# Kernel tuning notes

Measured on AMD Instinct MI355X. Metric: run time of the kernel, lower is better.

## Reference

```python
"""Hybrid diffusion / flow-matching backbone over latent tokens: 4 interleaved layers.

Layer i uses token mixer (i mod 2): even layers a bidirectional Griffin recurrent block (RG-LRU),
odd layers 2-D neighbourhood attention. Each layer is followed by a squared-ReLU MLP. Every sub-layer
is pre-RMSNorm with adaLN shift/scale/gate from SiLU(c) (latent) or SiLU(c_ctx) (context prefix).
Context tokens pass through the same weights but read only context; latent tokens read context + latent.

Inputs:  x (BATCH, SEQ, D_MODEL), c (BATCH, D_MODEL), ctx (BATCH, CTX_LEN, D_MODEL), c_ctx (D_MODEL,)
         plus per-layer parameters (see setup_inputs).
Output:  latent stream (BATCH, SEQ, D_MODEL) after a final RMSNorm.
"""
import jax, jax.numpy as jnp
from jax import lax

D_MODEL = 2048
BATCH = 4
SEQ = 2048
DEPTH = 4

GRID_W = 64
CTX_LEN = 256
N_MIXERS = 2
N_HEADS = 16
HEAD_DIM = D_MODEL // N_HEADS
WIN_ROWS_MAX = 8
WIN_COLS = 16
LRU_BLOCK = 256
LRU_WIDTH = -(-4 * D_MODEL // (3 * LRU_BLOCK)) * LRU_BLOCK
N_LRU_BLOCKS = LRU_WIDTH // LRU_BLOCK
CONV_WIDTH = 4
LRU_C = 8.0
D_FF = 4 * D_MODEL
N_MOD = 6
EPS = 1e-6
N_LRU_LAYERS = (DEPTH + 1) // 2
N_NA_LAYERS = DEPTH // 2


def _rmsnorm(x, g):
    xf = x.astype(jnp.float32)
    xf = xf * lax.rsqrt(jnp.mean(xf * xf, axis=-1, keepdims=True) + EPS)
    return xf.astype(x.dtype) * g


def _modulate(h, shift, scale):
    return h * (1.0 + scale) + shift


def _sq_relu_mlp(h, w1, w2):
    return jnp.square(jax.nn.relu(h @ w1)) @ w2


def _centred_dwconv(u, w, b):
    left = CONV_WIDTH // 2
    right = CONV_WIDTH - 1 - left
    y = lax.conv_general_dilated(u, w[:, None, :].astype(u.dtype), window_strides=(1,),
                                 padding=[(left, right)], dimension_numbers=('NWC', 'WIO', 'NWC'),
                                 feature_group_count=u.shape[-1])
    return y + b


def _block_diag(u, w, b):
    bsz, length, _ = u.shape
    ub = u.reshape(bsz, length, N_LRU_BLOCKS, LRU_BLOCK)
    return (jnp.einsum('blnj,njk->blnk', ub, w) + b).reshape(bsz, length, LRU_WIDTH)


def _rglru_coeffs(u, lam, w_a, b_a, w_x, b_x):
    uf = u.astype(jnp.float32)
    r = jax.nn.sigmoid(_block_diag(uf, w_a.astype(jnp.float32), b_a.astype(jnp.float32)))
    i_g = jax.nn.sigmoid(_block_diag(uf, w_x.astype(jnp.float32), b_x.astype(jnp.float32)))
    log_a = -LRU_C * r * jax.nn.softplus(-lam.astype(jnp.float32))
    a = jnp.exp(log_a)
    b = jnp.sqrt(-jnp.expm1(2.0 * log_a)) * (i_g * uf)
    return a, b


def _linear_scan(a, b, h0):
    def combine(l, r):
        return (l[0] * r[0], r[0] * l[1] + r[1])
    a_cum, h = lax.associative_scan(combine, (a, b), axis=1)
    return h + a_cum * h0[:, None, :]


def _flip(t, direction):
    return t[:, ::-1] if direction == 1 else t


def _rglru_mixer(h, hc, w_in, conv_w, conv_b, lam, w_a, b_a, w_x, b_x, w_out, need_ctx):
    gate, u = jnp.split(h @ w_in, 2, axis=-1)
    if need_ctx:
        gate_c, u_c = jnp.split(hc @ w_in, 2, axis=-1)
    else:
        u_c = hc @ w_in[:, LRU_WIDTH:]
    u = _centred_dwconv(u, conv_w, conv_b)
    u_c = _centred_dwconv(u_c, conv_w, conv_b)
    ys, ys_c = [], []
    for d in range(2):
        a_c, b_c = _rglru_coeffs(_flip(u_c, d), lam[d], w_a[d], b_a[d], w_x[d], b_x[d])
        h_c = _linear_scan(a_c, b_c, jnp.zeros_like(a_c[:, 0]))
        a_l, b_l = _rglru_coeffs(_flip(u, d), lam[d], w_a[d], b_a[d], w_x[d], b_x[d])
        h_l = _linear_scan(a_l, b_l, h_c[:, -1])
        ys.append(_flip(h_l, d))
        if need_ctx:
            ys_c.append(_flip(h_c, d))
    y = (ys[0] + ys[1]).astype(h.dtype)
    out = (jax.nn.gelu(gate) * y) @ w_out
    out_c = None
    if need_ctx:
        y_c = (ys_c[0] + ys_c[1]).astype(hc.dtype)
        out_c = (jax.nn.gelu(gate_c) * y_c) @ w_out
    return out, out_c


def _na_mixer(h, hc, w_qkv, rpb, w_o, need_ctx):
    bsz, length, _ = h.shape
    rows = length // GRID_W
    kh = min(WIN_ROWS_MAX, rows)
    scale = HEAD_DIM ** -0.5
    q, k, v = jnp.split(h @ w_qkv, 3, axis=-1)
    q = q.reshape(bsz, rows, GRID_W, N_HEADS, HEAD_DIM)
    k = k.reshape(bsz, rows, GRID_W, N_HEADS, HEAD_DIM)
    v = v.reshape(bsz, rows, GRID_W, N_HEADS, HEAD_DIM)
    if need_ctx:
        qc, kc, vc = jnp.split(hc @ w_qkv, 3, axis=-1)
        qc = qc.reshape(bsz, CTX_LEN, N_HEADS, HEAD_DIM)
    else:
        kc, vc = jnp.split(hc @ w_qkv[:, D_MODEL:], 2, axis=-1)
    kc = kc.reshape(bsz, CTX_LEN, N_HEADS, HEAD_DIM)
    vc = vc.reshape(bsz, CTX_LEN, N_HEADS, HEAD_DIM)

    cols = jnp.arange(GRID_W)
    col_start = jnp.clip(cols - WIN_COLS // 2, 0, GRID_W - WIN_COLS)
    col_idx = col_start[:, None] + jnp.arange(WIN_COLS)[None, :]
    col_off = col_idx - cols[:, None] + (WIN_COLS - 1)
    bias_cols = rpb[:, :, col_off].astype(jnp.float32)

    def row_block(r):
        rs = jnp.clip(r - kh // 2, 0, rows - kh)
        q_r = lax.dynamic_index_in_dim(q, r, axis=1, keepdims=False)
        k_win = lax.dynamic_slice_in_dim(k, rs, kh, axis=1)[:, :, col_idx]
        v_win = lax.dynamic_slice_in_dim(v, rs, kh, axis=1)[:, :, col_idx]
        row_off = rs + jnp.arange(kh) - r + (WIN_ROWS_MAX - 1)
        bias = jnp.transpose(bias_cols[:, row_off], (0, 2, 1, 3))
        s_loc = jnp.einsum('bwhd,bawkhd->bhwak', q_r, k_win).astype(jnp.float32) * scale + bias[None]
        s_ctx = jnp.einsum('bwhd,bchd->bhwc', q_r, kc).astype(jnp.float32) * scale
        s = jnp.concatenate([s_loc.reshape(bsz, N_HEADS, GRID_W, kh * WIN_COLS), s_ctx], axis=-1)
        p = jax.nn.softmax(s, axis=-1).astype(v.dtype)
        p_loc = p[..., :kh * WIN_COLS].reshape(bsz, N_HEADS, GRID_W, kh, WIN_COLS)
        p_ctx = p[..., kh * WIN_COLS:]
        return (jnp.einsum('bhwak,bawkhd->bwhd', p_loc, v_win)
                + jnp.einsum('bhwc,bchd->bwhd', p_ctx, vc))

    o = lax.map(row_block, jnp.arange(rows))
    o = jnp.transpose(o, (1, 0, 2, 3, 4)).reshape(bsz, length, D_MODEL)
    out = o @ w_o
    out_c = None
    if need_ctx:
        s_c = jnp.einsum('bqhd,bkhd->bhqk', qc, kc).astype(jnp.float32) * scale
        p_c = jax.nn.softmax(s_c, axis=-1).astype(vc.dtype)
        o_c = jnp.einsum('bhqk,bkhd->bqhd', p_c, vc).reshape(bsz, CTX_LEN, D_MODEL)
        out_c = o_c @ w_o
    return out, out_c


def setup_inputs(seed: int = 0) -> dict:
    key = jax.random.key(seed)
    ks = jax.random.split(key, 24)
    f32 = jnp.float32
    nrm = lambda k, shape, s: jax.random.normal(k, shape, f32) * s
    u = jax.random.uniform(ks[12], (N_LRU_LAYERS, 2, LRU_WIDTH), f32, minval=0.9, maxval=0.999)
    s_lam = u ** (1.0 / LRU_C)
    lru_lambda = jnp.log(s_lam) - jnp.log1p(-s_lam)
    return {
        'x': nrm(ks[0], (BATCH, SEQ, D_MODEL), 1.0),
        'c': nrm(ks[1], (BATCH, D_MODEL), 1.0),
        'ctx': nrm(ks[2], (BATCH, CTX_LEN, D_MODEL), 1.0),
        'c_ctx': nrm(ks[3], (D_MODEL,), 1.0),
        'ada_w': nrm(ks[4], (DEPTH, D_MODEL, N_MOD * D_MODEL), 0.5 * D_MODEL ** -0.5),
        'ada_b': nrm(ks[5], (DEPTH, N_MOD * D_MODEL), 0.02),
        'norm1_g': 1.0 + nrm(ks[6], (DEPTH, D_MODEL), 0.02),
        'norm2_g': 1.0 + nrm(ks[7], (DEPTH, D_MODEL), 0.02),
        'mlp_w1': nrm(ks[8], (DEPTH, D_MODEL, D_FF), D_MODEL ** -0.5),
        'mlp_w2': nrm(ks[9], (DEPTH, D_FF, D_MODEL), D_FF ** -0.5),
        'lru_w_in': nrm(ks[10], (N_LRU_LAYERS, D_MODEL, 2 * LRU_WIDTH), D_MODEL ** -0.5),
        'lru_conv_w': nrm(ks[11], (N_LRU_LAYERS, CONV_WIDTH, LRU_WIDTH), CONV_WIDTH ** -0.5),
        'lru_conv_b': nrm(ks[13], (N_LRU_LAYERS, LRU_WIDTH), 0.02),
        'lru_lambda': lru_lambda,
        'lru_wa': nrm(ks[14], (N_LRU_LAYERS, 2, N_LRU_BLOCKS, LRU_BLOCK, LRU_BLOCK), LRU_BLOCK ** -0.5),
        'lru_ba': nrm(ks[15], (N_LRU_LAYERS, 2, N_LRU_BLOCKS, LRU_BLOCK), 0.02),
        'lru_wx': nrm(ks[16], (N_LRU_LAYERS, 2, N_LRU_BLOCKS, LRU_BLOCK, LRU_BLOCK), LRU_BLOCK ** -0.5),
        'lru_bx': nrm(ks[17], (N_LRU_LAYERS, 2, N_LRU_BLOCKS, LRU_BLOCK), 0.02),
        'lru_w_out': nrm(ks[18], (N_LRU_LAYERS, LRU_WIDTH, D_MODEL), LRU_WIDTH ** -0.5),
        'na_w_qkv': nrm(ks[19], (N_NA_LAYERS, D_MODEL, 3 * D_MODEL), D_MODEL ** -0.5),
        'na_rpb': nrm(ks[20], (N_NA_LAYERS, N_HEADS, 2 * WIN_ROWS_MAX - 1, 2 * WIN_COLS - 1), 0.1),
        'na_w_o': nrm(ks[21], (N_NA_LAYERS, D_MODEL, D_MODEL), D_MODEL ** -0.5),
        'final_g': 1.0 + nrm(ks[22], (D_MODEL,), 0.02),
    }


def reference(x, c, ctx, c_ctx, ada_w, ada_b, norm1_g, norm2_g, mlp_w1, mlp_w2,
              lru_w_in, lru_conv_w, lru_conv_b, lru_lambda, lru_wa, lru_ba, lru_wx, lru_bx, lru_w_out,
              na_w_qkv, na_rpb, na_w_o, final_g):
    xc = ctx
    silu_c = jax.nn.silu(c)
    silu_cc = jax.nn.silu(c_ctx)
    for i in range(DEPTH):
        need_ctx = i < DEPTH - 1
        mods = silu_c @ ada_w[i] + ada_b[i]
        sh1, sc1, gt1, sh2, sc2, gt2 = [m[:, None, :] for m in jnp.split(mods, N_MOD, axis=-1)]
        if need_ctx:
            csh1, csc1, cgt1, csh2, csc2, cgt2 = jnp.split(silu_cc @ ada_w[i] + ada_b[i], N_MOD, axis=-1)
        else:
            csh1, csc1 = jnp.split(silu_cc @ ada_w[i][:, :2 * D_MODEL] + ada_b[i][:2 * D_MODEL], 2, axis=-1)
        h = _modulate(_rmsnorm(x, norm1_g[i]), sh1, sc1)
        hc = _modulate(_rmsnorm(xc, norm1_g[i]), csh1, csc1)
        j = i // N_MIXERS
        if i % N_MIXERS == 0:
            out, out_c = _rglru_mixer(h, hc, lru_w_in[j], lru_conv_w[j], lru_conv_b[j], lru_lambda[j],
                                      lru_wa[j], lru_ba[j], lru_wx[j], lru_bx[j], lru_w_out[j], need_ctx)
        else:
            out, out_c = _na_mixer(h, hc, na_w_qkv[j], na_rpb[j], na_w_o[j], need_ctx)
        x = x + gt1 * out
        h2 = _modulate(_rmsnorm(x, norm2_g[i]), sh2, sc2)
        x = x + gt2 * _sq_relu_mlp(h2, mlp_w1[i], mlp_w2[i])
        if need_ctx:
            xc = xc + cgt1 * out_c
            hc2 = _modulate(_rmsnorm(xc, norm2_g[i]), csh2, csc2)
            xc = xc + cgt2 * _sq_relu_mlp(hc2, mlp_w1[i], mlp_w2[i])
    return _rmsnorm(x, final_g)
```

## Files before the change

### kernel.hip

```cpp
#include <hip/hip_runtime.h>
#include <cstdint>
#include <cstdio>

#ifndef FAST_MLP
#define FAST_MLP 1
#endif
#ifndef FAST_NA
#define FAST_NA 1
#endif
#ifndef FAST_LRU
#define FAST_LRU 1
#endif
#ifndef REP_PRO
#define REP_PRO 1
#endif
#ifndef REP_NORM
#define REP_NORM 1
#endif
#ifndef REP_ATTN
#define REP_ATTN 1
#endif
#ifndef REP_SCAN
#define REP_SCAN 1
#endif
// ... 590 lines not shown
#define XB_SPIN(cond, bar) do { unsigned _sp = 0; while (cond) { __builtin_amdgcn_s_sleep(1); \
    if ((++_sp & 255u) == 0u) { if (xb_ld(&(bar)[XB_TMO])) break; if (_sp > XB_SPIN_CAP) { atomicAdd(&(bar)[XB_TMO], 1u); break; } } } } while (0)
struct XcdBarrier { unsigned* bar; unsigned x; volatile LAS unsigned* st; };
__device__ __forceinline__ XcdBarrier xcd_barrier_post(unsigned* bar, volatile LAS unsigned* st) {
    XcdBarrier b; b.bar = bar; b.x = xb_xcc_id(); b.st = st;
    if (threadIdx.x == 0) (void)xb_add(&bar[XB_XCNT(b.x)], 1u);
    return b;
}
__device__ __forceinline__ void xcd_barrier_complete(unsigned* bar, unsigned x, unsigned& nloc, unsigned& nx) {
    const unsigned G = gridDim.x * gridDim.y * gridDim.z;
    unsigned sum, cnt, mine, sp = 0u;
    for (;;) {
        sum = 0u; cnt = 0u; mine = 0u;
#pragma unroll
        for (unsigned j = 0; j < 16; ++j) { const unsigned c = xb_ld(&bar[XB_XCNT(j)]); sum += c; cnt += (c > 0u) ? 1u : 0u; mine = (j == x) ? c : mine; }
        if (sum == G) break;
        __builtin_amdgcn_s_sleep(1);
        if ((++sp & 255u) == 0u) { if (xb_ld(&bar[XB_TMO])) break; if (sp > XB_SPIN_CAP) { atomicAdd(&bar[XB_TMO], 1u); break; } }
    }
    nloc = mine > 0u ? mine : 1u; nx = cnt > 0u ? cnt : 1u;
}
__device__ __forceinline__ void xcd_barrier(const XcdBarrier& b) {
    asm volatile("s_waitcnt vmcnt(0)" ::: "memory");
    __syncthreads();
    if (threadIdx.x == 0) {
        unsigned* bar = b.bar;
        __builtin_amdgcn_s_waitcnt(0);
        unsigned nloc = b.st[0], nx = b.st[1];
        if (nloc == 0u) { xcd_barrier_complete(bar, b.x, nloc, nx); b.st[0] = nloc; b.st[1] = nx; }
        const unsigned old = xb_add(&bar[XB_XSUB(b.x)], 1u);
        const unsigned gen = old / nloc;
        if (old + 1u == (gen + 1u) * nloc) {
            __builtin_amdgcn_fence(__ATOMIC_RELEASE, "agent");
            asm volatile("s_waitcnt vmcnt(0)" ::: "memory");
            const unsigned og = xb_add(&bar[XB_TOP], 1u);
            const unsigned tg = og / nx;
            if (og + 1u == (tg + 1u) * nx) xb_add(&bar[XB_TOPGEN], 1u);
            else XB_SPIN(xb_ld(&bar[XB_TOPGEN]) == tg, bar);
            __builtin_amdgcn_fence(__ATOMIC_ACQUIRE, "agent");
            xb_add(&bar[XB_XGEN(b.x)], 1u);
            asm volatile("s_waitcnt vmcnt(0)" ::: "memory");
        } else {
            XB_SPIN(xb_ld(&bar[XB_XGEN(b.x)]) == gen, bar);
            __builtin_amdgcn_fence(__ATOMIC_ACQUIRE, "agent");
            asm volatile("s_waitcnt vmcnt(0)" ::: "memory");
        }
    }
    __syncthreads();
}

constexpr size_t MiB = 1u << 20;
constexpr size_t WS_CTL = 0, CTL_ZERO_BYTES = 1 * MiB;
constexpr size_t WS_MODS = 1 * MiB;
constexpr size_t WS_WIN = 2 * MiB;
constexpr size_t WS_WG = 46 * MiB;
constexpr size_t WS_WOUT = 57 * MiB;
constexpr size_t WS_WQKV = 79 * MiB;
constexpr size_t WS_WO = 127 * MiB;
constexpr size_t WS_W1 = 143 * MiB;
constexpr size_t WS_W2 = 271 * MiB;
constexpr size_t WS_X = 399 * MiB;
constexpr size_t WS_XN = 471 * MiB;
constexpr size_t WS_BIG = 507 * MiB;
constexpr size_t WS_O = 651 * MiB;
constexpr size_t WS_CA = 687 * MiB;
constexpr size_t WS_UC = 688 * MiB;
constexpr size_t WS_LA = 738 * MiB;
constexpr size_t WS_BB = 838 * MiB;
constexpr size_t WS_Z = 938 * MiB;
constexpr size_t WS_AGGA = 988 * MiB, WS_AGGH = 995 * MiB, WS_CARRY = 1002 * MiB;
constexpr size_t WS_SLAB = 1009 * MiB;
constexpr size_t WS_FAST_END = 1073 * MiB;
constexpr size_t WS_NV = 688 * MiB;
static_assert((long long)WS_XN - (long long)WS_X == pg8::RN_DXN && (long long)WS_BB - (long long)WS_X == pg8::RN_DSLOT && (long long)WS_CTL + 131072 - (long long)WS_X == pg8::RN_DCNT && CTL_ZERO_BYTES >= 131072 + 32 * 256, "fused-norm exchange: slots (256 KiB at WS_BB, otherwise unused), panel counters in CTL");
constexpr int CW_BAR = 4096;
constexpr int CW_SPLIT = 16384;

constexpr int NWAVES = 8, NTHREADS = 512;
constexpr int LDS_BYTES = 147456;
constexpr int LDS_MISC = 131072;
constexpr int PH_PROLOGUE = 0, PH_NORM0 = 1, PH_LAYER0 = 2, PH_PER_LAYER = 12, PH_END = PH_LAYER0 + PH_PER_LAYER * DEPTH;

struct Args {
    const float* in[23]; float* out; unsigned char* ws; int ph_lo, ph_hi;
};

__device__ __forceinline__ float wave_sum(float v) {
#pragma unroll
    for (int o = 1; o < 64; o <<= 1) v += __shfl_xor(v, o);
    return v;
}
__device__ __forceinline__ void transpose_item(const float* W, int K, int N, bf16_t* WT, int k0, int n0, int dst_row0, int lane) {
    const int kb = lane & 7, nl = lane >> 3;
    const float* src = W + (size_t)(k0 + 8 * kb) * N + n0 + 4 * nl;
    f32x4 v[8];
#pragma unroll
    for (int i = 0; i < 8; ++i) v[i] = __builtin_nontemporal_load((const f32x4*)(src + (size_t)i * N));
    bf16_t* dst = WT + (size_t)(dst_row0 + 4 * nl) * K + k0 + 8 * kb;
#pragma unroll
    for (int j = 0; j < 4; ++j) { u32x4 o; o.x = pk2(v[0][j], v[1][j]); o.y = pk2(v[2][j], v[3][j]); o.z = pk2(v[4][j], v[5][j]); o.w = pk2(v[6][j], v[7][j]);
        *(u32x4*)(dst + (size_t)j * K) = o; }
}
__device__ __forceinline__ void transpose_group(int r, const float* src, int K, int N, bf16_t* dst, int lane) {
    const int nblk = N / 32, per = (K / 64) * nblk; const int mat = r / per, q = r % per, kb = q / nblk, nb = q % nblk;
    transpose_item(src + (size_t)mat * K * N, K, N, dst + (size_t)mat * N * K, 64 * kb, 32 * nb, 32 * nb, lane);
}


__device__ __forceinline__ unsigned char* tabp(volatile LAS unsigned* ptab, int i) {
    unsigned base = (unsigned)(size_t)ptab; asm volatile("" : "+v"(base));
    const u32x2 w = *(volatile LAS u32x2*)(base + 8u * (unsigned)i);
    return (unsigned char*)(GAS unsigned char*)(((unsigned long long)(unsigned)__builtin_amdgcn_readfirstlane((int)w.y) << 32) | (unsigned)__builtin_amdgcn_readfirstlane((int)w.x));
}
constexpr int C_W = (D / 64) * (FF / 32), C_IN = (D / 64) * (2 * LW / 32), C_OUT = (LW / 64) * (D / 32), C_QKV = (D / 64) * (3 * D / 32), C_O = (D / 64) * (D / 32), C_G = 2 * NLB * 2 * 32;
struct ConvAddr { const float* src; bf16_t* dst; int N, K; };
__device__ __forceinline__ ConvAddr conv_addr(volatile LAS unsigned* ptab, int kind, int l, int r, int lane) {
    unsigned char* ws = tabp(ptab, 24); const int kbl = lane & 7, nl = lane >> 3; ConvAddr a;
    if (kind == 6) { const int matl = r >> 5, q = r & 31, kb = q >> 3, nb = q & 7;
        const int gsel = matl & 1, db = matl >> 1, blk = db % NLB, d = db / NLB;
        const float* s0 = (const float*)tabp(ptab, gsel ? 16 : 14) + (size_t)((l * 2 + d) * NLB + blk) * LB * LB;
        const int n0 = 32 * nb, half = n0 >> 7, chn = n0 & 127, drow = blk * 1024 + ((d * 2 + half) * 2 + gsel) * 128 + chn;
        a.N = LB; a.K = LB; a.src = s0 + (size_t)(64 * kb + 8 * kbl) * LB + n0 + 4 * nl;
        a.dst = (bf16_t*)(ws + WS_WG) + (size_t)l * (NLB * 1024) * LB + (size_t)(drow + 4 * nl) * LB + 64 * kb + 8 * kbl;
        return a; }
    int K, N, inp; size_t wso;
    switch (kind) { case 0: K = D; N = FF; inp = 8; wso = WS_W1; break; case 1: K = FF; N = D; inp = 9; wso = WS_W2; break; case 2: K = D; N = 2 * LW; inp = 10; wso = WS_WIN; break;
                    case 3: K = LW; N = D; inp = 18; wso = WS_WOUT; break; case 4: K = D; N = 3 * D; inp = 19; wso = WS_WQKV; break; default: K = D; N = D; inp = 21; wso = WS_WO; break; }
    const int nblk = N / 32, kb = r / nblk, nb = r % nblk;
    a.N = N; a.K = K; a.src = (const float*)tabp(ptab, inp) + (size_t)l * K * N + (size_t)(64 * kb + 8 * kbl) * N + 32 * nb + 4 * nl;
    a.dst = (bf16_t*)(ws + wso) + (size_t)l * N * K + (size_t)(32 * nb + 4 * nl) * K + 64 * kb + 8 * kbl;
    return a;
}
__device__ __forceinline__ void conv_load(const ConvAddr& a, f32x4 (&v)[8]) {
#pragma unroll
    for (int i = 0; i < 8; ++i) v[i] = __builtin_nontemporal_load((const f32x4*)(a.src + (size_t)i * a.N));
}
__device__ __forceinline__ void conv_store(const ConvAddr& a, const f32x4 (&v)[8]) {
#pragma unroll
    for (int j = 0; j < 4; ++j) { u32x4 o; o.x = pk2(v[0][j], v[1][j]); o.y = pk2(v[2][j], v[3][j]); o.z = pk2(v[4][j], v[5][j]); o.w = pk2(v[6][j], v[7][j]);
        *(u32x4*)(a.dst + (size_t)j * a.K) = o; }
}
#define CSEG(kind, l, cnt) if (!fnd_ && r < (cnt)) { ck_ = (kind); cl_ = (l); fnd_ = true; } else if (!fnd_) r -= (cnt)
#define CSEGO(kind, l, off, cnt) if (!fnd_ && r < (cnt)) { ck_ = (kind); cl_ = (l); r += (off); fnd_ = true; } else if (!fnd_) r -= (cnt)
#define CONV_RUN(it0, st, nit, SEGS) do { for (int it_ = (it0); it_ < (nit); it_ += 2 * (st)) { ConvAddr ca_, cb_; f32x4 va_[8], vb_[8]; const bool two_ = it_ + (st) < (nit); \
        { int r = it_, ck_ = 0, cl_ = 0; bool fnd_ = false; SEGS; ca_ = conv_addr(ptab, ck_, cl_, r, lane); } conv_load(ca_, va_); \
        { int r = two_ ? it_ + (st) : it_, ck_ = 0, cl_ = 0; bool fnd_ = false; SEGS; cb_ = conv_addr(ptab, ck_, cl_, r, lane); } conv_load(cb_, vb_); \
        __builtin_amdgcn_sched_barrier(0); conv_store(ca_, va_); if (two_) conv_store(cb_, vb_); } } while (0)
__device__ __forceinline__ void ada_fill_ssil(volatile LAS unsigned* ptab, LAS unsigned char* lds, int tid) {
    const float* c = (const float*)tabp(ptab, 1); const float* c_ctx = (const float*)tabp(ptab, 3); LAS float* ssil = (LAS float*)lds;
    for (int i = tid; i < 5 * D; i += NTHREADS) { const int m = i / D, k = i % D; const float v = m < 4 ? c[m * D + k] : c_ctx[k]; ssil[i] = v / (1.f + expf(-v)); }
    __syncthreads();
}
constexpr int ADA_IT = 96;
__device__ __forceinline__ void ada_wg_item(volatile LAS unsigned* ptab, LAS unsigned char* lds, int it, int tid) {
    int lane = tid & 63; asm volatile("" : "+v"(lane)); const int wave = __builtin_amdgcn_readfirstlane(tid >> 6);
    const float* ada_w = (const float*)tabp(ptab, 4); const float* ada_b = (const float*)tabp(ptab, 5); float* mods = (float*)(tabp(ptab, 24) + WS_MODS);
    LAS float* ssil = (LAS float*)lds; LAS float* red = (LAS float*)(lds + 40960);
    const int layer = it / ADA_IT, col0 = (it % ADA_IT) * 128;
    const int kr = lane >> 5, c4 = lane & 31;
    const float* W = ada_w + ((size_t)layer * D + wave * 256 + 16 * kr) * MODW + col0 + 4 * c4;
    f32x4 a0 = {0.f, 0.f, 0.f, 0.f}, a1 = a0, a2 = a0, a3 = a0, a4 = a0;
    const LAS float* sp = ssil + wave * 256 + 16 * kr;
    for (int k = 0; k < 256; k += 32) {
        f32x4 wv[16];
#pragma unroll
        for (int kk = 0; kk < 16; ++kk) wv[kk] = __builtin_nontemporal_load((const f32x4*)(W + (size_t)(k + kk) * MODW));
#pragma unroll
        for (int hh = 0; hh < 4; ++hh) { const int k4 = k + 4 * hh;
            const f32x4 s0 = *(const LAS f32x4*)(sp + k4), s1 = *(const LAS f32x4*)(sp + D + k4), s2 = *(const LAS f32x4*)(sp + 2 * D + k4), s3 = *(const LAS f32x4*)(sp + 3 * D + k4), s4 = *(const LAS f32x4*)(sp + 4 * D + k4);
#pragma unroll
            for (int kk = 0; kk < 4; ++kk) { const f32x4 w4 = wv[4 * hh + kk]; a0 += w4 * s0[kk]; a1 += w4 * s1[kk]; a2 += w4 * s2[kk]; a3 += w4 * s3[kk]; a4 += w4 * s4[kk]; } }
    }
    { LAS f32x4* rw = (LAS f32x4*)(red + (wave * 2 + kr) * 5 * 128) + c4;
      rw[0] = a0; rw[32] = a1; rw[64] = a2; rw[96] = a3; rw[128] = a4; }
    __syncthreads();
    for (int i = tid; i < 5 * 128; i += NTHREADS) { const int m = i >> 7, l = i & 127; float s = 0.f;
#pragma unroll
        for (int w2 = 0; w2 < 16; ++w2) s += red[w2 * 5 * 128 + m * 128 + l];
        mods[((size_t)layer * 5 + m) * MODW + col0 + l] = s + ada_b[(size_t)layer * MODW + col0 + l]; }
    __syncthreads();
}

#define FILLER(U, ADA_FIRST, NIT, SEGS) do { int Gl = G; asm volatile("" : "+s"(Gl)); const int nfull = (U) % Gl; \
    if (nfull == 0 || bxp >= nfull) { const int rank = nfull ? bxp - nfull : bxp, nidle = nfull ? Gl - nfull : Gl, nada = ((ADA_FIRST) >= 0 && nidle > ADA_IT) ? ADA_IT : 0; \
        int tid = threadIdx.x; asm volatile("" : "+v"(tid)); const int lane = tid & 63, wave = __builtin_amdgcn_readfirstlane(tid >> 6); \
        if ((ADA_FIRST) >= 0 && nada == 0) { ada_fill_ssil(ptab, lds, tid); for (int it_ = rank; it_ < ADA_IT; it_ += nidle) ada_wg_item(ptab, lds, (ADA_FIRST) + it_, tid); }     \
        if (rank < nada) { ada_fill_ssil(ptab, lds, tid); ada_wg_item(ptab, lds, (ADA_FIRST) + rank, tid); } \
        else CONV_RUN((rank - nada) * NWAVES + wave, (nidle - nada) * NWAVES, NIT, SEGS); } } while (0)

#define FILLER2(K, ADA_FIRST, NIT, SEGS) do { int Gl = G; asm volatile("" : "+s"(Gl)); const int cc_ = __builtin_amdgcn_readfirstlane(*(volatile const LAS int*)(lds + pg8::CC_TAB_OFF + 4 * (K))); \
    if (cc_ >= Gl || bxp >= cc_) { const int rank = cc_ >= Gl ? bxp : bxp - cc_, nidle = cc_ >= Gl ? Gl : Gl - cc_; \
        int tid = threadIdx.x; asm volatile("" : "+v"(tid)); const int lane = tid & 63, wave = __builtin_amdgcn_readfirstlane(tid >> 6); \
        if ((ADA_FIRST) >= 0) { ada_fill_ssil(ptab, lds, tid); for (int it_ = rank; it_ < ADA_IT; it_ += nidle) ada_wg_item(ptab, lds, (ADA_FIRST) + it_, tid); } \
        CONV_RUN(rank * NWAVES + wave, nidle * NWAVES, NIT, SEGS); } } while (0)

__device__ __forceinline__ void norm_load(const float* xrow, f32x4 (&v)[8], int lane) {
    const f32x4* xr = (const f32x4*)xrow + lane;
#pragma unroll
    for (int j = 0; j < 8; ++j) v[j] = xr[64 * j];
}
__device__ __forceinline__ void norm_load(const bf16_t* xrow, f32x4 (&v)[8], int lane) {
    const u32x2* xr = (const u32x2*)xrow + lane; u32x2 r[8];
#pragma unroll
    for (int j = 0; j < 8; ++j) r[j] = xr[64 * j];
#pragma unroll
    for (int j = 0; j < 8; ++j) v[j] = (f32x4){bf_lo(r[j].x), bf_hi(r[j].x), bf_lo(r[j].y), bf_hi(r[j].y)};
}
template <int MODE>
__device__ __forceinline__ void norm_vecs(const float* g, const float* sh, const float* sc, f32x4 (&GG)[8], f32x4 (&SS)[8], int lane) {
#pragma unroll
    for (int j = 0; j < 8; ++j) { GG[j] = ((const f32x4*)g)[lane + 64 * j];
        if (MODE == 0) { GG[j] = GG[j] * (((const f32x4*)sc)[lane + 64 * j] + 1.f); SS[j] = ((const f32x4*)sh)[lane + 64 * j]; } }
}
template <int MODE>
__device__ __forceinline__ void norm_apply(f32x4 (&v)[8], bf16_t* xcopy, const f32x4 (&GG)[8], const f32x4 (&SS)[8], bf16_t* obf, float* of32, int lane, const float* slabrow = nullptr, const float* gate = nullptr) {
    float ss = 0.f;
    if (slabrow) {
#pragma unroll
        for (int jh = 0; jh < 2; ++jh) { u32x2 p[4][8];
#pragma unroll
            for (int jj = 0; jj < 4; ++jj) { const int j = jh * 4 + jj; const u32x2* sp = (const u32x2*)((const bf16_t*)slabrow + (size_t)j * 8 * 65536) + lane;
#pragma unroll
                for (int s = 0; s < 8; ++s) p[jj][s] = sp[(size_t)s * 16384]; }
            __builtin_amdgcn_sched_barrier(0);
#pragma unroll
            for (int jj = 0; jj < 4; ++jj) { const int j = jh * 4 + jj; const f32x4 gt = ((const f32x4*)gate)[lane + 64 * j];
                f32x4 a = {bf_lo(p[jj][0].x), bf_hi(p[jj][0].x), bf_lo(p[jj][0].y), bf_hi(p[jj][0].y)};
#pragma unroll
                for (int s = 1; s < 8; ++s) a += (f32x4){bf_lo(p[jj][s].x), bf_hi(p[jj][s].x), bf_lo(p[jj][s].y), bf_hi(p[jj][s].y)};
                v[j] += gt * a; }
            __builtin_amdgcn_sched_barrier(0); } }
#pragma unroll
    for (int j = 0; j < 8; ++j) ss += (v[j].x * v[j].x + v[j].y * v[j].y) + (v[j].z * v[j].z + v[j].w * v[j].w);
    const float rstd = rsqrtf(wave_sum(ss) * (1.f / D) + 1e-6f);
    if (xcopy) {
#pragma unroll
        for (int j = 0; j < 8; ++j) { u32x2 w; w.x = pk2(v[j].x, v[j].y); w.y = pk2(v[j].z, v[j].w); ((u32x2*)xcopy)[lane + 64 * j] = w; } }
#pragma unroll
    for (int j = 0; j < 8; ++j) { const int c4 = lane + 64 * j;
        f32x4 h = v[j] * rstd * GG[j];
        if (MODE == 0) { h = h + SS[j]; u32x2 w; w.x = pk2(h.x, h.y); w.y = pk2(h.z, h.w); ((u32x2*)obf)[c4] = w; }
        else ((f32x4*)of32)[c4] = h; }
}
#define NORM_LATENT(VECS, ROWSRC, APPLY) do { const int rpw_ = (ML + NGW - 1) / NGW; const int r0_ = gw * rpw_, r1_ = (r0_ + rpw_ < ML) ? r0_ + rpw_ : ML; \
    if (r0_ < r1_) { f32x4 GG[8], SS[8], vA[8], vB[8]; int mc_ = r0_ / SEQ; VECS(mc_); norm_load(ROWSRC(r0_), vA, lane); \
        for (int r_ = r0_; r_ < r1_; r_ += 2) { \
            { const int rn_ = (r_ + 1 < r1_) ? r_ + 1 : r_; norm_load(ROWSRC(rn_), vB, lane); } \
            if (r_ / SEQ != mc_) { mc_ = r_ / SEQ; VECS(mc_); } \
            APPLY(vA, r_); \
            if (r_ + 1 < r1_) { { const int rn_ = (r_ + 2 < r1_) ? r_ + 2 : r_ + 1; norm_load(ROWSRC(rn_), vA, lane); } \
                if ((r_ + 1) / SEQ != mc_) { mc_ = (r_ + 1) / SEQ; VECS(mc_); } \
                APPLY(vB, r_ + 1); } } } } while (0)

template <bool LOCAL>
__device__ __forceinline__ void attn_unit(const bf16_t* Q, const bf16_t* KT, const bf16_t* VT, bf16_t* O, LAS unsigned char* lds, int b, int h, int r, int w, int tq, int lane) {
    const int g = lane >> 4, q = lane & 15;
    const int qrow = LOCAL ? (b * SEQ + r * GRID_W + 16 * w + q) : (ML + b * CTX + 16 * tq + q);
    bf16x8 bq[4];
    { const bf16_t* qp = Q + (size_t)qrow * D + h * HD + 8 * g;
#pragma unroll
      for (int ks = 0; ks < 4; ++ks) bq[ks] = *(const bf16x8*)(qp + 32 * ks); }
    constexpr int NP = LOCAL ? 16 : 8, CP = LOCAL ? 8 : 0;
    f32x4 s[2 * NP];
    int rs = 0, ws = 0;
    if (LOCAL) { rs = r - 4; rs = rs < 0 ? 0 : (rs > 24 ? 24 : rs); ws = 16 * w - 8; ws = ws < 0 ? 0 : (ws > 32 ? 32 : ws); }
    const int rgl = b * SEQ + rs * GRID_W + ws;
    if (LOCAL) {
        const bf16_t* kloc = KT + ((size_t)(((rgl >> 3) + (q >> 2)) * NH + h)) * 1024 + (q & 3) * 32 + g * 8;
        bf16x8 ka[2][8];
#define ATT_KLOAD(buf, p) do { const bf16_t* kp_ = kloc + (size_t)((p) * 8 * NH) * 1024; \
        _Pragma("unroll") for (int f = 0; f < 2; ++f) _Pragma("unroll") for (int ks = 0; ks < 4; ++ks) ka[buf][f * 4 + ks] = *(const bf16x8*)(kp_ + f * 128 + ks * 256); } while (0)
        ATT_KLOAD(0, 0);
#pragma unroll
        for (int p = 0; p < 8; ++p) {
            __builtin_amdgcn_s_barrier();
            if (p + 1 < 8) ATT_KLOAD((p + 1) & 1, p + 1);
            __builtin_amdgcn_sched_barrier(0);
#pragma unroll
            for (int f = 0; f < 2; ++f) { f32x4 a = {0.f, 0.f, 0.f, 0.f};
#pragma unroll
                for (int ks = 0; ks < 4; ++ks) a = __builtin_amdgcn_mfma_f32_16x16x32_bf16(ka[p & 1][f * 4 + ks], bq[ks], a, 0, 0, 0);
                s[2 * p + f] = a; }
            __builtin_amdgcn_sched_barrier(0);
        }
#undef ATT_KLOAD
    }
    {
        const LAS unsigned char* kl = lds + (q >> 2) * 2048 + (((q & 3) * 4 + g) ^ ((q >> 2) & 2)) * 16;
#pragma unroll
        for (int p = 0; p < 8; ++p)
#pragma unroll
            for (int f = 0; f < 2; ++f) { f32x4 a = {0.f, 0.f, 0.f, 0.f};
#pragma unroll
                for (int ks = 0; ks < 4; ++ks) a = __builtin_amdgcn_mfma_f32_16x16x32_bf16(*(const LAS bf16x8*)(kl + p * 8192 + ks * 512 + f * 256), bq[ks], a, 0, 0, 0);
                s[2 * (CP + p) + f] = a; }
    }
    if (LOCAL) {
        const int c = 16 * w + q; int cs = c - 8; cs = cs < 0 ? 0 : (cs > 48 ? 48 : cs);
        const LAS float* rp = (const LAS float*)(lds + LDS_MISC + 1024);
#pragma unroll
        for (int p = 0; p < 8; ++p) { const int ro = (rs + p - r + 7) * 31;
#pragma unroll
            for (int f = 0; f < 2; ++f)
#pragma unroll
                for (int j = 0; j < 4; ++j) { const int kc = ws + 8 * g + 4 * f + j; const bool valid = (kc >= cs) && (kc < cs + 16);
                    int rel = kc - c + 15; rel = rel < 0 ? 0 : (rel > 30 ? 30 : rel);
                    const float bias = rp[ro + rel];
                    s[p * 2 + f][j] = valid ? s[p * 2 + f][j] + bias : -INFINITY; } }
    }
    float mx = -INFINITY;
#pragma unroll
    for (int i = 0; i < 2 * NP; ++i) mx = fmaxf(mx, fmaxf(fmaxf(s[i][0], s[i][1]), fmaxf(s[i][2], s[i][3])));
    mx = fmaxf(mx, __shfl_xor(mx, 16)); mx = fmaxf(mx, __shfl_xor(mx, 32));
    float sum = 0.f; const float mxl = mx * 1.4426950408889634f;
    bf16x8 pb[NP];
#pragma unroll
    for (int p = 0; p < NP; ++p) { float e[8];
#pragma unroll
        for (int f = 0; f < 2; ++f)
#pragma unroll
            for (int j = 0; j < 4; ++j) { e[4 * f + j] = fast_exp2(fmaf(s[2 * p + f][j], 1.4426950408889634f, -mxl)); sum += e[4 * f + j]; }
        u32x4 pw; pw.x = cvt_pk_bf16(e[0], e[1]); pw.y = cvt_pk_bf16(e[2], e[3]); pw.z = cvt_pk_bf16(e[4], e[5]); pw.w = cvt_pk_bf16(e[6], e[7]);
        pb[p] = __builtin_bit_cast(bf16x8, pw); }
    sum += __shfl_xor(sum, 16); sum += __shfl_xor(sum, 32);
    f32x4 o[8];
#pragma unroll
    for (int df = 0; df < 8; ++df) o[df] = (f32x4){0.f, 0.f, 0.f, 0.f};
    if (LOCAL) {
        const bf16_t* vloc = VT + ((size_t)(((rgl >> 3) + g) * NH + h)) * 1024 + q * 8;
        bf16x8 va[2][8];
#define ATT_VLOAD(buf, p) do { const bf16_t* vp_ = vloc + (size_t)((p) * 8 * NH) * 1024; \
        _Pragma("unroll") for (int df = 0; df < 8; ++df) va[buf][df] = *(const bf16x8*)(vp_ + df * 128); } while (0)
        ATT_VLOAD(0, 0);
#pragma unroll
        for (int p = 0; p < 8; ++p) {
            __builtin_amdgcn_s_barrier();
            if (p + 1 < 8) ATT_VLOAD((p + 1) & 1, p + 1);
            __builtin_amdgcn_sched_barrier(0);
#pragma unroll
            for (int df = 0; df < 8; ++df) o[df] = __builtin_amdgcn_mfma_f32_16x16x32_bf16(va[p & 1][df], pb[p], o[df], 0, 0, 0);
            __builtin_amdgcn_sched_barrier(0);
        }
#undef ATT_VLOAD
    }
    {
        const LAS unsigned char* vl = lds + 65536 + g * 2048 + q * 16;
#pragma unroll
        for (int p = 0; p < 8; ++p)
#pragma unroll
            for (int df = 0; df < 8; ++df) o[df] = __builtin_amdgcn_mfma_f32_16x16x32_bf16(*(const LAS bf16x8*)(vl + p * 8192 + df * 256), pb[CP + p], o[df], 0, 0, 0);
    }
    const float inv = 1.f / sum;
    bf16_t* op = O + (size_t)qrow * D + h * HD + 4 * g;
#pragma unroll
    for (int df = 0; df < 8; ++df) { u32x2 wv; wv.x = cvt_pk_bf16(o[df][0] * inv, o[df][1] * inv); wv.y = cvt_pk_bf16(o[df][2] * inv, o[df][3] * inv); *(u32x2*)(op + 16 * df) = wv; }
}

#define LRU_STEP(h, l, x) do { const float a_ = fast_exp2(l); h = fmaf(a_, h, __builtin_amdgcn_sqrtf(fmaxf(fmaf(-a_, a_, 1.f), 0.f)) * (x)); } while (0)
__global__ void __launch_bounds__(NTHREADS, 2) mega(Args args) {
    extern __shared__ __attribute__((aligned(16))) unsigned char lds_raw[];
    LAS unsigned char* lds = (LAS unsigned char*)lds_raw;
    const int G = gridDim.x; const int bx = blockIdx.x; const int vcu = ((G & 7) == 0) ? (bx & 7) * (G >> 3) + (bx >> 3) : bx;
    const int NGW = G * NWAVES;
    const int lo = args.ph_lo, hi = args.ph_hi;
    volatile LAS unsigned* ptab = (volatile LAS unsigned*)(lds + LDS_MISC + 64);
    { const int tid = threadIdx.x;
    for (int u = tid; u < (LDS_BYTES - LDS_MISC) / 4; u += NTHREADS) ((LAS unsigned*)(lds + LDS_MISC))[u] = 0u;
    __syncthreads();
    if (tid < 25) { const unsigned long long pv = tid < 23 ? (unsigned long long)args.in[tid] : (tid == 23 ? (unsigned long long)args.out : (unsigned long long)args.ws);
        ptab[2 * tid] = (unsigned)pv; ptab[2 * tid + 1] = (unsigned)(pv >> 32); }
    if (tid == 32) { volatile LAS int* cct = (volatile LAS int*)(lds + pg8::CC_TAB_OFF); static_assert(pg8::CC_TAB_OFF == LDS_MISC + 512, "cc table");
        cct[1] = pg8::gemm_cc(36 * (2 * LW / 256), G); cct[2] = pg8::gemm_cc(36 * (2 * D / 256) + (D / 256) * 36, G); cct[3] = pg8::gemm_cc(36 * NLB * 4, G); cct[4] = pg8::gemm_cc(36 * (FF / 256), G); }
    __syncthreads(); }
    unsigned char* const ws0 = args.ws;
    XcdBarrier bar; bar.bar = (unsigned*)(ws0 + WS_CTL) + CW_BAR; bar.x = 0; bar.st = nullptr;
    const bool multi = (hi - lo) > 1;
    if (multi) bar = xcd_barrier_post((unsigned*)(ws0 + WS_CTL) + CW_BAR, (volatile LAS unsigned*)(lds + LDS_MISC + 32));
    bool need_bar = false;
#define IN(k) (lo <= (k) && (k) < hi)
#define TABP(i) tabp(ptab, (i))
#define INP(i) ((const float*)TABP(i))
#define WSF(off) ((float*)(wsl + (off)))
#define WSB(off) ((bf16_t*)(wsl + (off)))
#define PHASE_BEGIN() if (need_bar) xcd_barrier(bar); need_bar = true; int tid = threadIdx.x; asm volatile("" : "+v"(tid)); const int lane = tid & 63, wave = __builtin_amdgcn_readfirstlane(tid >> 6), gw = vcu * NWAVES + wave; (void)lane; (void)gw; unsigned char* const wsl = TABP(24); (void)wsl; int bxp = bx; asm volatile("" : "+s"(bxp)); (void)bxp

    if (IN(PH_PROLOGUE)) {
        PHASE_BEGIN();
        for (int rep = 0; rep < REP_PRO; ++rep) {
        __syncthreads();
        ada_fill_ssil(ptab, lds, tid);
        constexpr int ADA0 = ADA_IT;
        { const float* lam = INP(13); float* CAw = WSF(WS_CA);
          for (int i = gw * 64 + lane; i < 2 * 2 * LW; i += NGW * 64) CAw[i] = -8.f * log1pf(expf(-lam[i])) * 1.4426950408889634f; }
        constexpr int NITEMS = C_IN;
#define SEGS_P CSEG(2, 0, C_IN)
        if (G > 2 * ADA0) { if (vcu < ADA0) ada_wg_item(ptab, lds, vcu, tid); else CONV_RUN((vcu - ADA0) * NWAVES + wave, (G - ADA0) * NWAVES, NITEMS, SEGS_P); }
        else { for (int it_ = vcu; it_ < ADA0; it_ += G) ada_wg_item(ptab, lds, it_, tid); CONV_RUN(vcu * NWAVES + wave, G * NWAVES, NITEMS, SEGS_P); }
#undef SEGS_P
        }
    }
    if (IN(PH_NORM0)) {
        PHASE_BEGIN();
        const float* x = INP(0); const float* ctx = INP(2); const float* norm1_g = INP(6); const float* mods = WSF(WS_MODS); bf16_t* X = WSB(WS_X); bf16_t* XN = WSB(WS_XN);
#define VECS0(m) norm_vecs<0>(norm1_g, mods + (size_t)(m) * MODW, mods + (size_t)(m) * MODW + D, GG, SS, lane)
#define SRC0(r) (x + (size_t)(r) * D)
#define APP0(v, r) norm_apply<0>(v, nullptr, GG, SS, XN + (size_t)(r) * D, nullptr, lane)
        for (int rep = 0; rep < REP_NORM; ++rep) {
            NORM_LATENT(VECS0, SRC0, APP0);
            { f32x4 GG[8], SS[8]; VECS0(4);
              for (int row = ML + gw; row < M; row += NGW) { f32x4 v[8]; norm_load(ctx + (size_t)(row - ML) * D, v, lane); norm_apply<0>(v, X + (size_t)row * D, GG, SS, XN + (size_t)row * D, nullptr, lane); } } }
#undef VECS0
#undef SRC0
#undef APP0
    }
    for (int L = 0; L < DEPTH; ++L) {
        const int base = PH_LAYER0 + PH_PER_LAYER * L; const bool lru = !(L & 1); const int j = L >> 1; const bool lastL = (L == DEPTH - 1);
        const int nMrows = lastL ? 32 : 36;
        if (IN(base + 0)) {
            if (threadIdx.x == 0 && lru) { const int U_ = 36 * (2 * LW / 256), R_ = (U_ + G - 1) / G + (L == 0 ? 1 : 0); int c_ = ((U_ + R_ - 1) / R_ + 7) & ~7; if ((G & 7) || c_ > G) c_ = G;
                ((volatile LAS int*)(lds + pg8::CC_TAB_OFF))[1] = c_; }
            PHASE_BEGIN();
            if (lru) {
                pg8::Gemm g{WSB(WS_XN), WSB(WS_WIN) + (size_t)j * (2 * LW) * D, D, D, D, -1, nullptr, nullptr, 0}; pg8::StaticOrder S; S.init(36, 2 * LW / 256, G, bxp);
                pg8::EpiAct<0> E{WSB(WS_BIG), 2 * LW};
                pg8::gemm_phase<pg8::EpiAct<0>, true, true, 1>(lds, g, S, E);
#define SEGS_A CSEG(6, 0, C_G); CSEG(3, 0, C_OUT); CSEG(0, 0, C_W); CSEG(1, 0, C_W); CSEG(4, 0, C_QKV); CSEG(5, 0, C_O); CSEG(0, 1, C_W)
#define SEGS_E CSEG(1, 2, C_W); CSEG(4, 1, C_QKV); CSEG(5, 1, C_O)
                if (L == 0) FILLER2(1, ADA_IT, C_G + C_OUT + 3 * C_W + C_QKV + C_O, SEGS_A);
                if (L == 2) FILLER2(1, -1, C_W + C_QKV + C_O, SEGS_E);
#undef SEGS_A
#undef SEGS_E
            } else {
                const bf16_t* wq = WSB(WS_WQKV) + (size_t)j * (3 * D) * D; const bf16_t* XN = WSB(WS_XN);
                pg8::Gemm g{XN, wq, D, D, D, -1, wq + (size_t)(2 * D) * D, XN, 0}; pg8::StaticOrder S; S.init(36, 2 * D / 256, G, bxp, D / 256, 36);
                pg8::EpiQKV E{WSB(WS_BIG), WSB(WS_BIG + 36 * MiB), WSB(WS_BIG + 72 * MiB), 0.08838834764831845f};
                pg8::gemm_phase<pg8::EpiQKV, true, true, 2>(lds, g, S, E);
#define SEGS_C CSEG(3, 1, C_OUT); CSEG(6, 1, C_G); CSEGO(1, 1, 0, C_W / 2)
#define SEGS_F CSEG(1, 3, C_W)
                if (L == 1) FILLER2(2, 3 * ADA_IT, C_OUT + C_G + C_W / 2, SEGS_C);
                if (L == 3) FILLER2(2, -1, C_W, SEGS_F);
#undef SEGS_C
#undef SEGS_F
            }
        }
        if (IN(base + 1)) {
            PHASE_BEGIN();
            if (lru) {
                const float* cw = INP(11) + (size_t)j * 4 * LW; const float* cb = INP(12) + (size_t)j * LW; const bf16_t* GU = WSB(WS_BIG); bf16_t* UC = WSB(WS_UC);
                for (int rep = 0; rep < REP_CONV; ++rep)
                for (int it = gw; it < 288 * NLB; it += NGW) {
                    const int strip = it / NLB, cg = it % NLB, ch = cg * 256 + 4 * lane;
                    int seg0, seglen, t0; if (strip < 256) { seg0 = (strip >> 6) * SEQ; seglen = SEQ; t0 = (strip & 63) * 32; } else { const int s2 = strip - 256; seg0 = ML + (s2 >> 3) * CTX; seglen = CTX; t0 = (s2 & 7) * 32; }
                    const f32x4 w0 = *(const f32x4*)(cw + ch), w1 = *(const f32x4*)(cw + LW + ch), w2 = *(const f32x4*)(cw + 2 * LW + ch), w3 = *(const f32x4*)(cw + 3 * LW + ch), bv = *(const f32x4*)(cb + ch);
                    u32x2 uw[35];
#pragma unroll
                    for (int i = 0; i < 35; ++i) { const int t = t0 - 2 + i; const int tc = t < 0 ? 0 : (t >= seglen ? seglen - 1 : t); uw[i] = *(const u32x2*)(GU + (size_t)(seg0 + tc) * (2 * LW) + LW + ch); }
                    __builtin_amdgcn_sched_barrier(0);
                    auto cvu = [&](int i) -> f32x4 { const int t = t0 - 2 + i; const float z = (t < 0 || t >= seglen) ? 0.f : 1.f; return (f32x4){bf_lo(uw[i].x) * z, bf_hi(uw[i].x) * z, bf_lo(uw[i].y) * z, bf_hi(uw[i].y) * z}; };
                    f32x4 um2 = cvu(0), um1 = cvu(1), u0 = cvu(2);
#pragma unroll
                    for (int t = 0; t < 32; ++t) { const f32x4 up1 = cvu(t + 3);
                        const f32x4 y = w0 * um2 + w1 * um1 + w2 * u0 + w3 * up1 + bv;
                        u32x2 wv; wv.x = pk2(y.x, y.y); wv.y = pk2(y.z, y.w); *(u32x2*)(UC + (size_t)(seg0 + t0 + t) * LW + ch) = wv;
                        um2 = um1; um1 = u0; u0 = up1; }
                }
            } else {
                const bf16_t* Qb = WSB(WS_BIG); const bf16_t* KTp = WSB(WS_BIG + 36 * MiB); const bf16_t* VTp = WSB(WS_BIG + 72 * MiB); bf16_t* Ob = WSB(WS_O);
                const float* rpg = INP(20) + (size_t)j * NH * 465;
                for (int rep = 0; rep < REP_ATTN; ++rep)
                for (int it = vcu; it < BATCH * NH * 4; it += G) { const int qr = it & 3, h = (it >> 2) & 15, b = it >> 6;
                    __syncthreads();
                    { const int oc0 = (ML + b * CTX) >> 3;
                      for (int ci = tid; ci < 4096; ci += NTHREADS) { const int o = ci >> 7, wq = ci & 127;
                          const u32x4 kv = *(const u32x4*)(KTp + ((size_t)((oc0 + o) * NH + h)) * 1024 + wq * 8);
                          *(LAS u32x4*)(lds + o * 2048 + (wq & ~15) * 16 + ((wq & 15) ^ (o & 2)) * 16) = kv;
                          const u32x4 vv = *(const u32x4*)(VTp + ((size_t)((oc0 + o) * NH + h)) * 1024 + wq * 8);
                          *(LAS u32x4*)(lds + 65536 + o * 2048 + wq * 16) = vv; }
                      LAS float* rp = (LAS float*)(lds + LDS_MISC + 1024);
                      for (int i = tid; i < 465; i += NTHREADS) rp[i] = rpg[h * 465 + i]; }
                    __syncthreads();
#pragma unroll 1
                    for (int rd = 0; rd < 4; ++rd) attn_unit<true>(Qb, KTp, VTp, Ob, lds, b, h, 8 * qr + 2 * rd + (wave >> 2), wave & 3, 0, lane);
                    if (!lastL && wave < 4) attn_unit<false>(Qb, KTp, VTp, Ob, lds, b, h, 0, 0, 4 * qr + wave, lane);
                }
                __syncthreads();
            }
        }
        if (lru) {
            if (IN(base + 2)) {
                PHASE_BEGIN();
                const bf16_t* UC = WSB(WS_UC);
                pg8::Gemm g{UC, WSB(WS_WG) + (size_t)j * (NLB * 1024) * LB, LW, LB, LB, 2, nullptr, nullptr, 0}; pg8::StaticOrder S; S.init(36, NLB * 4, G, bxp);
                pg8::EpiGates E{UC, (unsigned*)(wsl + WS_LA), INP(15) + (size_t)j * 2 * LW, INP(17) + (size_t)j * 2 * LW, WSF(WS_CA) + (size_t)j * 2 * LW};
                for (int rep = 0; rep < REP_GATES; ++rep) pg8::gemm_phase<pg8::EpiGates, false, true>(lds, g, S, E);
#define SEGS_H0 CSEG(5, 0, C_O)
#define SEGS_H1 CSEG(5, 1, C_O)
#undef SEGS_H0
#undef SEGS_H1
            }
            if (IN(base + 3)) {
                PHASE_BEGIN();
                const unsigned* LB = (const unsigned*)(wsl + WS_LA); float* AGGA = WSF(WS_AGGA); float* AGGH = WSF(WS_AGGH);
                for (int rep = 0; rep < REP_S1; ++rep)
                for (int it = gw; it < 2 * BATCH * 72 * 22; it += NGW) {
                    const int cg = it % 22, r1 = it / 22, q = r1 % 72, r2 = r1 / 72, b = r2 & 3, dir = r2 >> 2;
                    const int ch = cg * 128 + 2 * lane;
                    const int rbase = q < 8 ? ML + b * CTX + 32 * q : b * SEQ + 32 * (q - 8);
                    const unsigned* lp = LB + ((size_t)dir * M + rbase) * LW + ch;
                    float sl0 = 0.f, sl1 = 0.f, h0 = 0.f, h1 = 0.f;
                    u32x2 lb[32];
#pragma unroll
                    for (int t = 0; t < 32; ++t) lb[t] = *(const u32x2*)(lp + (size_t)t * LW);
                    __builtin_amdgcn_sched_barrier(0);
                    if (dir == 0) {
#pragma unroll
                        for (int t = 0; t < 32; ++t) { const float l0 = bf_lo(lb[t].x), l1 = bf_lo(lb[t].y); LRU_STEP(h0, l0, bf_hi(lb[t].x)); LRU_STEP(h1, l1, bf_hi(lb[t].y)); sl0 += l0; sl1 += l1; }
                    } else {
#pragma unroll
                        for (int t = 31; t >= 0; --t) { const float l0 = bf_lo(lb[t].x), l1 = bf_lo(lb[t].y); LRU_STEP(h0, l0, bf_hi(lb[t].x)); LRU_STEP(h1, l1, bf_hi(lb[t].y)); sl0 += l0; sl1 += l1; }
                    }
                    const size_t o = ((size_t)(dir * BATCH + b) * 72 + q) * LW + ch;
                    *(f32x2*)(AGGA + o) = (f32x2){fast_exp2(sl0), fast_exp2(sl1)}; *(f32x2*)(AGGH + o) = (f32x2){h0, h1};
                }
            }
            if (IN(base + 4)) {
                PHASE_BEGIN();
                const float* AGGA = WSF(WS_AGGA); const float* AGGH = WSF(WS_AGGH); float* CARRY = WSF(WS_CARRY);
                for (int rep = 0; rep < REP_S2; ++rep)
                for (int i = (wave * G + vcu) * 64 + lane; i < 2 * BATCH * LW; i += NGW * 64) {
                    const int ch = i % LW, db = i / LW, dir = db >> 2;
                    const size_t o = (size_t)db * 72 * LW + ch; float h = 0.f;
                    for (int bt = 0; bt < 2; ++bt) { float av[36], hv[36];
#pragma unroll
                        for (int k = 0; k < 36; ++k) { const int st = bt * 36 + k, q = dir ? (st < 8 ? 7 - st : 79 - st) : st; av[k] = AGGA[o + (size_t)q * LW]; hv[k] = AGGH[o + (size_t)q * LW]; }
#pragma unroll
                        for (int k = 0; k < 36; ++k) { const int st = bt * 36 + k, q = dir ? (st < 8 ? 7 - st : 79 - st) : st; CARRY[o + (size_t)q * LW] = h; h = av[k] * h + hv[k]; } }
                }
            }
            if (IN(base + 5)) {
                PHASE_BEGIN();
                const unsigned* LB = (const unsigned*)(wsl + WS_LA); const float* CARRY = WSF(WS_CARRY); const bf16_t* GU = WSB(WS_BIG); bf16_t* Zb = WSB(WS_Z);
                for (int rep = 0; rep < REP_S3; ++rep)
                for (int it = gw; it < BATCH * 72 * 22; it += NGW) {
                    const int cg = it % 22, r1 = it / 22, q = r1 % 72, b = r1 / 72;
                    const int ch = cg * 128 + 2 * lane;
                    const int rbase = q < 8 ? ML + b * CTX + 32 * q : b * SEQ + 32 * (q - 8);
                    const size_t ro = (size_t)rbase * LW + ch;
                    const size_t c0 = ((size_t)(0 * BATCH + b) * 72 + q) * LW + ch, c1 = ((size_t)(1 * BATCH + b) * 72 + q) * LW + ch;
                    float hf0[32], hf1[32];
                    { u32x2 lb[32]; const f32x2 hc = *(const f32x2*)(CARRY + c0);
#pragma unroll
                      for (int t = 0; t < 32; ++t) lb[t] = *(const u32x2*)(LB + ro + (size_t)t * LW);
                      __builtin_amdgcn_sched_barrier(0);
                      float h0 = hc.x, h1 = hc.y;
#pragma unroll
                      for (int t = 0; t < 32; ++t) { LRU_STEP(h0, bf_lo(lb[t].x), bf_hi(lb[t].x)); LRU_STEP(h1, bf_lo(lb[t].y), bf_hi(lb[t].y)); hf0[t] = h0; hf1[t] = h1; } }
                    { u32x2 lb[32]; unsigned gwv[32]; const f32x2 hc = *(const f32x2*)(CARRY + c1);
                      const unsigned* l1p = LB + (size_t)M * LW + ro;
#pragma unroll
                      for (int t = 0; t < 32; ++t) { lb[t] = *(const u32x2*)(l1p + (size_t)t * LW); gwv[t] = *(const unsigned*)(GU + (size_t)(rbase + t) * (2 * LW) + ch); }
                      __builtin_amdgcn_sched_barrier(0);
                      float h0 = hc.x, h1 = hc.y;
#pragma unroll
                      for (int t = 31; t >= 0; --t) { LRU_STEP(h0, bf_lo(lb[t].x), bf_hi(lb[t].x)); LRU_STEP(h1, bf_lo(lb[t].y), bf_hi(lb[t].y));
                          const float g0 = bf_lo(gwv[t]), g1 = bf_hi(gwv[t]);
                          const float z0 = g0 * fast_sigmoid(1.5957691216057308f * (g0 + 0.044715f * g0 * g0 * g0)) * (hf0[t] + h0);
                          const float z1 = g1 * fast_sigmoid(1.5957691216057308f * (g1 + 0.044715f * g1 * g1 * g1)) * (hf1[t] + h1);
                          *(unsigned*)(Zb + ro + (size_t)t * LW) = pk2(z0, z1); } }
                }
            }
        }
        if (IN(base + 6)) {
            PHASE_BEGIN();
            const bf16_t* Ao = lru ? WSB(WS_Z) : WSB(WS_O); const bf16_t* Bo = lru ? WSB(WS_WOUT) + (size_t)j * D * LW : WSB(WS_WO) + (size_t)j * D * D; const int Ko = lru ? LW : D;
            pg8::Gemm g{Ao, Bo, Ko, Ko, Ko, -1, Ao, Bo, 1};
            pg8::StaticOrder S; if (lastL) S.init(32, D / 256, G, bxp); else if (G == 256) S.init(32, D / 256, -G, bxp + 256, 4, D / 256, 1);
            else S.init(32, D / 256, G, bxp, 4, D / 256, 1);
            if (L == 0) { pg8::EpiResidT<true, 1> E{WSB(WS_X), WSF(WS_MODS) + (size_t)L * 5 * MODW, 2, WSF(WS_SLAB), INP(0), INP(7) + (size_t)L * D, 3 * D, 64u * (2 * L + 1), lds};
                pg8::gemm_phase<pg8::EpiResidT<true, 1>, true, true>(lds, g, S, E); }
            else { pg8::EpiResidT<false, 1> E{WSB(WS_X), WSF(WS_MODS) + (size_t)L * 5 * MODW, 2, WSF(WS_SLAB), nullptr, INP(7) + (size_t)L * D, 3 * D, 64u * (2 * L + 1), lds};
                pg8::gemm_phase<pg8::EpiResidT<false, 1>, true, true>(lds, g, S, E); }
// ... 140 lines not shown
```

Baseline: 4.277 ms.

## Defer non-critical layer-0 adaLN columns from prologue into layer-0 filler work

New measurement: 4.215 ms (median of 2 runs). About the same (-1.5%).

```diff
diff --git a/kernel.hip b/kernel.hip
--- a/kernel.hip
+++ b/kernel.hip
@@ -766,16 +766,17 @@
     __syncthreads();
 }
 constexpr int ADA_IT = 96;
-__device__ __forceinline__ void ada_wg_item(volatile LAS unsigned* ptab, LAS unsigned char* lds, int it, int tid) {
+template <int COLS>
+__device__ __forceinline__ void ada_wg_item_t(volatile LAS unsigned* ptab, LAS unsigned char* lds, int layer, int col0, int tid) {
     int lane = tid & 63; asm volatile("" : "+v"(lane)); const int wave = __builtin_amdgcn_readfirstlane(tid >> 6);
     const float* ada_w = (const float*)tabp(ptab, 4); const float* ada_b = (const float*)tabp(ptab, 5); float* mods = (float*)(tabp(ptab, 24) + WS_MODS);
     LAS float* ssil = (LAS float*)lds; LAS float* red = (LAS float*)(lds + 40960);
-    const int layer = it / ADA_IT, col0 = (it % ADA_IT) * 128;
-    const int kr = lane >> 5, c4 = lane & 31;
+    constexpr int LPR = COLS / 4, RPI = 64 / LPR;
+    const int kr = lane / LPR, c4 = lane % LPR;
     const float* W = ada_w + ((size_t)layer * D + wave * 256 + 16 * kr) * MODW + col0 + 4 * c4;
     f32x4 a0 = {0.f, 0.f, 0.f, 0.f}, a1 = a0, a2 = a0, a3 = a0, a4 = a0;
     const LAS float* sp = ssil + wave * 256 + 16 * kr;
-    for (int k = 0; k < 256; k += 32) {
+    for (int k = 0; k < 256; k += 16 * RPI) {
         f32x4 wv[16];
 #pragma unroll
         for (int kk = 0; kk < 16; ++kk) wv[kk] = __builtin_nontemporal_load((const f32x4*)(W + (size_t)(k + kk) * MODW));
@@ -785,15 +786,16 @@
 #pragma unroll
             for (int kk = 0; kk < 4; ++kk) { const f32x4 w4 = wv[4 * hh + kk]; a0 += w4 * s0[kk]; a1 += w4 * s1[kk]; a2 += w4 * s2[kk]; a3 += w4 * s3[kk]; a4 += w4 * s4[kk]; } }
     }
-    { LAS f32x4* rw = (LAS f32x4*)(red + (wave * 2 + kr) * 5 * 128) + c4;
-      rw[0] = a0; rw[32] = a1; rw[64] = a2; rw[96] = a3; rw[128] = a4; }
+    { LAS f32x4* rw = (LAS f32x4*)(red + (wave * RPI + kr) * 5 * COLS) + c4;
+      rw[0] = a0; rw[LPR] = a1; rw[2 * LPR] = a2; rw[3 * LPR] = a3; rw[4 * LPR] = a4; }
     __syncthreads();
-    for (int i = tid; i < 5 * 128; i += NTHREADS) { const int m = i >> 7, l = i & 127; float s = 0.f;
-#pragma unroll
-        for (int w2 = 0; w2 < 16; ++w2) s += red[w2 * 5 * 128 + m * 128 + l];
+    for (int i = tid; i < 5 * COLS; i += NTHREADS) { const int m = i / COLS, l = i % COLS; float s = 0.f;
+#pragma unroll
+        for (int w2 = 0; w2 < 8 * RPI; ++w2) s += red[w2 * 5 * COLS + m * COLS + l];
         mods[((size_t)layer * 5 + m) * MODW + col0 + l] = s + ada_b[(size_t)layer * MODW + col0 + l]; }
     __syncthreads();
 }
+__device__ __forceinline__ void ada_wg_item(volatile LAS unsigned* ptab, LAS unsigned char* lds, int it, int tid) { ada_wg_item_t<128>(ptab, lds, it / ADA_IT, (it % ADA_IT) * 128, tid); }
 
 #define FILLER(U, ADA_FIRST, NIT, SEGS) do { int Gl = G; asm volatile("" : "+s"(Gl)); const int nfull = (U) % Gl; \
     if (nfull == 0 || bxp >= nfull) { const int rank = nfull ? bxp - nfull : bxp, nidle = nfull ? Gl - nfull : Gl, nada = ((ADA_FIRST) >= 0 && nidle > ADA_IT) ? ADA_IT : 0; \
@@ -802,10 +804,11 @@
         if (rank < nada) { ada_fill_ssil(ptab, lds, tid); ada_wg_item(ptab, lds, (ADA_FIRST) + rank, tid); } \
         else CONV_RUN((rank - nada) * NWAVES + wave, (nidle - nada) * NWAVES, NIT, SEGS); } } while (0)
 
-#define FILLER2(K, ADA_FIRST, NIT, SEGS) do { int Gl = G; asm volatile("" : "+s"(Gl)); const int cc_ = __builtin_amdgcn_readfirstlane(*(volatile const LAS int*)(lds + pg8::CC_TAB_OFF + 4 * (K))); \
+#define FILLER2(K, ADA_FIRST, NIT, SEGS) FILLER2N(K, ADA_FIRST, ADA_IT, NIT, SEGS)
+#define FILLER2N(K, ADA_FIRST, ADA_CNT, NIT, SEGS) do { int Gl = G; asm volatile("" : "+s"(Gl)); const int cc_ = __builtin_amdgcn_readfirstlane(*(volatile const LAS int*)(lds + pg8::CC_TAB_OFF + 4 * (K))); \
     if (cc_ >= Gl || bxp >= cc_) { const int rank = cc_ >= Gl ? bxp : bxp - cc_, nidle = cc_ >= Gl ? Gl : Gl - cc_; \
         int tid = threadIdx.x; asm volatile("" : "+v"(tid)); const int lane = tid & 63, wave = __builtin_amdgcn_readfirstlane(tid >> 6); \
-        if ((ADA_FIRST) >= 0) { ada_fill_ssil(ptab, lds, tid); for (int it_ = rank; it_ < ADA_IT; it_ += nidle) ada_wg_item(ptab, lds, (ADA_FIRST) + it_, tid); } \
+        if ((ADA_FIRST) >= 0) { ada_fill_ssil(ptab, lds, tid); for (int it_ = rank; it_ < (ADA_CNT); it_ += nidle) ada_wg_item(ptab, lds, (ADA_FIRST) + it_, tid); } \
         CONV_RUN(rank * NWAVES + wave, nidle * NWAVES, NIT, SEGS); } } while (0)
 
 __device__ __forceinline__ void norm_load(const float* xrow, f32x4 (&v)[8], int lane) {
@@ -1003,13 +1006,13 @@
         for (int rep = 0; rep < REP_PRO; ++rep) {
         __syncthreads();
         ada_fill_ssil(ptab, lds, tid);
-        constexpr int ADA0 = ADA_IT;
+        constexpr int ADA0 = 64;
         { const float* lam = INP(13); float* CAw = WSF(WS_CA);
           for (int i = gw * 64 + lane; i < 2 * 2 * LW; i += NGW * 64) CAw[i] = -8.f * log1pf(expf(-lam[i])) * 1.4426950408889634f; }
         constexpr int NITEMS = C_IN;
 #define SEGS_P CSEG(2, 0, C_IN)
-        if (G > 2 * ADA0) { if (vcu < ADA0) ada_wg_item(ptab, lds, vcu, tid); else CONV_RUN((vcu - ADA0) * NWAVES + wave, (G - ADA0) * NWAVES, NITEMS, SEGS_P); }
-        else { for (int it_ = vcu; it_ < ADA0; it_ += G) ada_wg_item(ptab, lds, it_, tid); CONV_RUN(vcu * NWAVES + wave, G * NWAVES, NITEMS, SEGS_P); }
+        if (G > 2 * ADA0) { if (vcu < ADA0) ada_wg_item_t<64>(ptab, lds, 0, vcu * 64, tid); else CONV_RUN((vcu - ADA0) * NWAVES + wave, (G - ADA0) * NWAVES, NITEMS, SEGS_P); }
+        else { for (int it_ = vcu; it_ < ADA0; it_ += G) ada_wg_item_t<64>(ptab, lds, 0, it_ * 64, tid); CONV_RUN(vcu * NWAVES + wave, G * NWAVES, NITEMS, SEGS_P); }
 #undef SEGS_P
         }
     }
@@ -1040,7 +1043,7 @@
                 pg8::gemm_phase<pg8::EpiAct<0>, true, true, 1>(lds, g, S, E);
 #define SEGS_A CSEG(6, 0, C_G); CSEG(3, 0, C_OUT); CSEG(0, 0, C_W); CSEG(1, 0, C_W); CSEG(4, 0, C_QKV); CSEG(5, 0, C_O); CSEG(0, 1, C_W)
 #define SEGS_E CSEG(1, 2, C_W); CSEG(4, 1, C_QKV); CSEG(5, 1, C_O)
-                if (L == 0) FILLER2(1, ADA_IT, C_G + C_OUT + 3 * C_W + C_QKV + C_O, SEGS_A);
+                if (L == 0) FILLER2N(1, 32, 160, C_G + C_OUT + 3 * C_W + C_QKV + C_O, SEGS_A);
                 if (L == 2) FILLER2(1, -1, C_W + C_QKV + C_O, SEGS_E);
 #undef SEGS_A
 #undef SEGS_E
```
